# Kernel optimization log

Hardware: AMD Instinct MI355X
Metric: run time of the kernel (lower is better)

The kernel has to match this reference:

```python
"""Hybrid parallel-branch decoder trunk: DEPTH post-norm (DeepNorm) layers.

Each layer reads the residual stream x (B, S, D) and applies ONE combined input
projection whose columns are partitioned among four parallel branches plus the
merge gates:
  A: causal multi-scale pooling mixer (windows 2/4/8/16, cumulative-sum form)
  B: gated linear attention (GLA, low-rank data-dependent decay, chunked)
  C: sliding-window (128) grouped-query attention with per-head sinks and
     partial rotary (first quarter of each head, theta 500000), banded blocks
  D: cross-attention (4 heads) into 256 memory tokens mem (B, 256, D)
Each branch output is multiplied by its own SiLU gate path, projected to D,
scaled by a per-channel sigmoid merge gate, summed, passed through one output
projection, and x <- LayerNorm(alpha * x + out).
Inputs: x (B,S,D) f32, mem (B,256,D) f32, positions (B,S) int32, weights.
Output: (B, S, D).
"""
import jax, jax.numpy as jnp
from jax import lax
import numpy as np

D_MODEL = 4096
BATCH = 2
SEQ = 4096
DEPTH = 2

MEM_LEN = 256
N_BRANCH = 4
BRANCH_WIDTH = D_MODEL // 4
POOL_WINDOWS = (2, 4, 8, 16)
POOL_GROUP = BRANCH_WIDTH // 4
GLA_HEADS = 4
GLA_DK = BRANCH_WIDTH // 2
GLA_DV = BRANCH_WIDTH
GLA_HEAD_DK = GLA_DK // GLA_HEADS
GLA_HEAD_DV = GLA_DV // GLA_HEADS
GLA_RANK = 16
GLA_TAU = 16.0
GLA_CHUNK = 64
SWA_HEAD_DIM = 64
SWA_Q_HEADS = BRANCH_WIDTH // SWA_HEAD_DIM
SWA_KV_HEADS = SWA_Q_HEADS // 8
SWA_GROUP = SWA_Q_HEADS // SWA_KV_HEADS
SWA_KV_WIDTH = SWA_KV_HEADS * SWA_HEAD_DIM
WINDOW = 128
SWA_BLOCK = 128
ROPE_THETA = 500000.0
ROPE_DIM = SWA_HEAD_DIM // 4
XA_HEADS = 4
XA_HEAD_DIM = BRANCH_WIDTH // XA_HEADS
LN_EPS = 1e-5
DEEPNORM_ALPHA = (2 * DEPTH) ** 0.25
DEEPNORM_BETA = (8 * DEPTH) ** -0.25

IN_SPLITS = (
    BRANCH_WIDTH, BRANCH_WIDTH,
    GLA_DK, GLA_DK, GLA_DV, GLA_DV, GLA_RANK,
    BRANCH_WIDTH, SWA_KV_WIDTH, SWA_KV_WIDTH, BRANCH_WIDTH,
    BRANCH_WIDTH, BRANCH_WIDTH,
    N_BRANCH * D_MODEL,
)
D_IN = sum(IN_SPLITS)


def _split_points():
    return [int(v) for v in np.cumsum(IN_SPLITS)[:-1]]


def layer_norm(x, g, b):
    xf = x.astype(jnp.float32)
    mu = jnp.mean(xf, axis=-1, keepdims=True)
    var = jnp.mean(jnp.square(xf - mu), axis=-1, keepdims=True)
    y = (xf - mu) * lax.rsqrt(var + LN_EPS) * g.astype(jnp.float32) + b.astype(jnp.float32)
    return y.astype(x.dtype)


def rope_partial(x, positions):
    half = ROPE_DIM // 2
    inv_freq = ROPE_THETA ** (-jnp.arange(0, ROPE_DIM, 2, dtype=jnp.float32) / ROPE_DIM)
    ang = positions.astype(jnp.float32)[:, :, None] * inv_freq
    cos = jnp.cos(ang)[:, :, None, :]
    sin = jnp.sin(ang)[:, :, None, :]
    xf = x.astype(jnp.float32)
    x1, x2, rest = xf[..., :half], xf[..., half:ROPE_DIM], xf[..., ROPE_DIM:]
    out = jnp.concatenate([x1 * cos - x2 * sin, x2 * cos + x1 * sin, rest], axis=-1)
    return out.astype(x.dtype)


def pool_mixer(u, w_pool, pool_scale):
    S = u.shape[1]
    t = jnp.arange(S)
    outs = []
    for gi, w in enumerate(POOL_WINDOWS):
        ug = u[..., gi * POOL_GROUP:(gi + 1) * POOL_GROUP].astype(jnp.float32)
        c = jnp.cumsum(ug, axis=1)
        c_lag = jnp.pad(c, ((0, 0), (w, 0), (0, 0)))[:, :S]
        cnt = jnp.minimum(t + 1, w).astype(jnp.float32)[None, :, None]
        pooled = (c - c_lag) / cnt - ug
        outs.append(jnp.einsum('bsc,cd->bsd', pooled.astype(u.dtype), w_pool[gi]))
    return jnp.concatenate(outs, axis=-1) * pool_scale


def gla_mixer(q, k, v, lr, w_gla_up, b_gla, gla_norm):
    B, S, _ = q.shape
    C = GLA_CHUNK
    n = S // C
    log_a = jax.nn.log_sigmoid((lr @ w_gla_up + b_gla).astype(jnp.float32)) / GLA_TAU

    def to_chunks(a, hd):
        return a.astype(jnp.float32).reshape(B, n, C, GLA_HEADS, hd).transpose(1, 0, 3, 2, 4)

    qc = to_chunks(q, GLA_HEAD_DK) * (GLA_HEAD_DK ** -0.5)
    kc = to_chunks(k, GLA_HEAD_DK)
    vc = to_chunks(v, GLA_HEAD_DV)
    gc = to_chunks(log_a, GLA_HEAD_DK)
    tri = jnp.tril(jnp.ones((C, C), dtype=bool))

    def step(state, inp):
        qb, kb, vb, gb = inp
        b = jnp.cumsum(gb, axis=2)
        o_inter = jnp.einsum('bhcd,bhde->bhce', qb * jnp.exp(b), state)
        diff = b[:, :, :, None, :] - b[:, :, None, :, :]
        diff = jnp.where(tri[None, None, :, :, None], diff, -jnp.inf)
        attn = jnp.sum(qb[:, :, :, None, :] * kb[:, :, None, :, :] * jnp.exp(diff), axis=-1)
        o_intra = jnp.einsum('bhij,bhje->bhie', attn, vb)
        b_last = b[:, :, -1:, :]
        k_dec = kb * jnp.exp(b_last - b)
        state = jnp.exp(b_last[:, :, 0, :])[..., None] * state + jnp.einsum('bhcd,bhce->bhde', k_dec, vb)
        return state, o_inter + o_intra

    state0 = jnp.zeros((B, GLA_HEADS, GLA_HEAD_DK, GLA_HEAD_DV), jnp.float32)
    _, o = lax.scan(step, state0, (qc, kc, vc, gc))
    o = o.transpose(1, 0, 3, 2, 4).reshape(B, S, GLA_HEADS, GLA_HEAD_DV)
    o = o * lax.rsqrt(jnp.mean(jnp.square(o), axis=-1, keepdims=True) + LN_EPS)
    o = o.reshape(B, S, GLA_DV) * gla_norm.astype(jnp.float32)
    return o.astype(q.dtype)


def swa_mixer(q, k, v, positions, sinks):
    B, S, _ = q.shape
    nb = S // SWA_BLOCK
    q = rope_partial(q.reshape(B, S, SWA_Q_HEADS, SWA_HEAD_DIM), positions) * (SWA_HEAD_DIM ** -0.5)
    k = rope_partial(k.reshape(B, S, SWA_KV_HEADS, SWA_HEAD_DIM), positions)
    v = v.reshape(B, S, SWA_KV_HEADS, SWA_HEAD_DIM)
    qb = q.reshape(B, nb, SWA_BLOCK, SWA_KV_HEADS, SWA_GROUP, SWA_HEAD_DIM)

    def band(a):
        ap = jnp.pad(a, ((0, 0), (SWA_BLOCK, 0), (0, 0), (0, 0)))
        ap = ap.reshape(B, nb + 1, SWA_BLOCK, SWA_KV_HEADS, SWA_HEAD_DIM)
        return jnp.concatenate([ap[:, :-1], ap[:, 1:]], axis=2)

    kb, vb = band(k), band(v)
    s = jnp.einsum('bnqkgd,bnskd->bnkgqs', qb, kb).astype(jnp.float32)
    qi = jnp.arange(SWA_BLOCK)
    sj = jnp.arange(2 * SWA_BLOCK)
    blk = jnp.arange(nb)
    diff = qi[:, None] + SWA_BLOCK - sj[None, :]
    key_abs = blk[:, None] * SWA_BLOCK - SWA_BLOCK + sj[None, :]
    valid = ((diff >= 0) & (diff < WINDOW))[None, :, :] & (key_abs >= 0)[:, None, :]
    s = jnp.where(valid[None, :, None, None, :, :], s, -jnp.inf)
    sink = sinks.astype(jnp.float32).reshape(SWA_KV_HEADS, SWA_GROUP)[None, None, :, :, None, None]
    sink = jnp.broadcast_to(sink, s.shape[:-1] + (1,))
    p = jax.nn.softmax(jnp.concatenate([s, sink], axis=-1), axis=-1)[..., :-1]
    o = jnp.einsum('bnkgqs,bnskd->bnqkgd', p.astype(vb.dtype), vb)
    return o.reshape(B, S, BRANCH_WIDTH)


def mem_attn(q, mem, w_mem_kv):
    B, S, _ = q.shape
    M = mem.shape[1]
    mkv = mem @ w_mem_kv
    mk = mkv[..., :BRANCH_WIDTH].reshape(B, M, XA_HEADS, XA_HEAD_DIM)
    mv = mkv[..., BRANCH_WIDTH:].reshape(B, M, XA_HEADS, XA_HEAD_DIM)
    qh = q.reshape(B, S, XA_HEADS, XA_HEAD_DIM)
    s = jnp.einsum('bshd,bmhd->bhsm', qh, mk).astype(jnp.float32) * (XA_HEAD_DIM ** -0.5)
    p = jax.nn.softmax(s, axis=-1)
    o = jnp.einsum('bhsm,bmhd->bshd', p.astype(mv.dtype), mv)
    return o.reshape(B, S, BRANCH_WIDTH)


def hybrid_layer(x, mem, positions, w_in, w_pool, pool_scale, w_gla_up, b_gla, gla_norm,
                 sinks, w_mem_kv, w_branch, w_out, ln_g, ln_b):
    h = x @ w_in
    (pool_u, pool_g, gq, gk, gv, gg, glr, sq, sk, sv, sg, xq, xg, mg) = jnp.split(h, _split_points(), axis=-1)
    o_pool = pool_mixer(pool_u, w_pool, pool_scale) * jax.nn.silu(pool_g)
    o_gla = gla_mixer(gq, gk, gv, glr, w_gla_up, b_gla, gla_norm) * jax.nn.silu(gg)
    o_swa = swa_mixer(sq, sk, sv, positions, sinks) * jax.nn.silu(sg)
    o_mem = mem_attn(xq, mem, w_mem_kv) * jax.nn.silu(xg)
    branches = (o_pool, o_gla, o_swa, o_mem)
    y = None
    for bi in range(N_BRANCH):
        gate = jax.nn.sigmoid(mg[..., bi * D_MODEL:(bi + 1) * D_MODEL])
        term = gate * (branches[bi] @ w_branch[bi])
        y = term if y is None else y + term
    out = y @ w_out
    return layer_norm(DEEPNORM_ALPHA * x + out, ln_g, ln_b)


def setup_inputs(seed: int = 0) -> dict:
    key = jax.random.key(seed)
    ks = jax.random.split(key, 16)
    f32 = jnp.float32
    x = jax.random.normal(ks[0], (BATCH, SEQ, D_MODEL), f32)
    mem = jax.random.normal(ks[1], (BATCH, MEM_LEN, D_MODEL), f32)
    offset = jax.random.randint(ks[2], (BATCH, 1), 0, 1024, dtype=jnp.int32)
    positions = (offset + jnp.arange(SEQ, dtype=jnp.int32)[None, :]).astype(jnp.int32)
    w_in = jax.random.normal(ks[3], (DEPTH, D_MODEL, D_IN), f32) * D_MODEL ** -0.5
    w_pool = jax.random.normal(ks[4], (DEPTH, len(POOL_WINDOWS), POOL_GROUP, POOL_GROUP), f32) * POOL_GROUP ** -0.5
    pool_scale = 1.0 + 0.02 * jax.random.normal(ks[5], (DEPTH, BRANCH_WIDTH), f32)
    w_gla_up = jax.random.normal(ks[6], (DEPTH, GLA_RANK, GLA_DK), f32) * GLA_RANK ** -0.5
    b_gla = 0.01 * jax.random.normal(ks[7], (DEPTH, GLA_DK), f32)
    gla_norm = 1.0 + 0.02 * jax.random.normal(ks[8], (DEPTH, GLA_DV), f32)
    sinks = 0.5 * jax.random.normal(ks[9], (DEPTH, SWA_Q_HEADS), f32)
    w_mem_kv = jax.random.normal(ks[10], (DEPTH, D_MODEL, 2 * BRANCH_WIDTH), f32) * D_MODEL ** -0.5
    w_branch = jax.random.normal(ks[11], (DEPTH, N_BRANCH, BRANCH_WIDTH, D_MODEL), f32) * (BRANCH_WIDTH ** -0.5 * DEEPNORM_BETA)
    w_out = jax.random.normal(ks[12], (DEPTH, D_MODEL, D_MODEL), f32) * (D_MODEL ** -0.5 * DEEPNORM_BETA)
    ln_g = 1.0 + 0.02 * jax.random.normal(ks[13], (DEPTH, D_MODEL), f32)
    ln_b = 0.02 * jax.random.normal(ks[14], (DEPTH, D_MODEL), f32)
    return {"x": x, "mem": mem, "positions": positions, "w_in": w_in, "w_pool": w_pool,
            "pool_scale": pool_scale, "w_gla_up": w_gla_up, "b_gla": b_gla, "gla_norm": gla_norm,
            "sinks": sinks, "w_mem_kv": w_mem_kv, "w_branch": w_branch, "w_out": w_out,
            "ln_g": ln_g, "ln_b": ln_b}


def reference(x, mem, positions, w_in, w_pool, pool_scale, w_gla_up, b_gla, gla_norm,
              sinks, w_mem_kv, w_branch, w_out, ln_g, ln_b):
    for l in range(DEPTH):
        x = hybrid_layer(x, mem, positions, w_in[l], w_pool[l], pool_scale[l], w_gla_up[l],
                         b_gla[l], gla_norm[l], sinks[l], w_mem_kv[l], w_branch[l], w_out[l],
                         ln_g[l], ln_b[l])
    return x
```

## Files before the change

kernel.hip:

```cpp
#include <hip/hip_runtime.h>
#include <cstdio>
#include <cstdint>

#ifndef F8ASM1
#define F8ASM1 0
#endif
#ifndef F8NB
#define F8NB 1
#endif
#ifndef MK_PER_PHASE
#define MK_PER_PHASE 0
#endif

#define DI __device__ __forceinline__
#define LAS __attribute__((address_space(3)))
#define GAS __attribute__((address_space(1)))
typedef unsigned short bf16;
typedef short bf16x8 __attribute__((ext_vector_type(8)));
typedef short s16x4 __attribute__((ext_vector_type(4)));
typedef short v4i16_t __attribute__((ext_vector_type(4)));
typedef float f32x4 __attribute__((ext_vector_type(4)));
typedef float f32x2 __attribute__((ext_vector_type(2)));
typedef unsigned u32x4 __attribute__((ext_vector_type(4)));
typedef unsigned u32x2 __attribute__((ext_vector_type(2)));
// ... 376 lines not shown
        for (int ai = 0; ai < 2; ++ai)
#pragma unroll
            for (int m = 0; m < 4; ++m) { const f32x4 v0 = y[ai][m][0], v1 = y[ai][m][1];
                u32x4 w; w.x = cvt_pk_bf16(v0[0], v0[1]); w.y = cvt_pk_bf16(v0[2], v0[3]); w.z = cvt_pk_bf16(v1[0], v1[1]); w.w = cvt_pk_bf16(v1[2], v1[3]);
                *(u32x4*)(Y + (size_t)(row0 + ai * 128 + m * 16) * DM + col0) = w; }
    }
};
struct SchedInProj {
    int G, c, n_extra; const char *XB, *WT, *MEMB, *WKV;
    static constexpr int NM = 32, NN = 38, NU = NM * NN;
    static constexpr size_t TSTEP = (size_t)256 * 4096 * 2;
    DI bool next(int i, pg8::Unit& u) const {
        const long L = (long)i * G + c;
        if (L < NU) { pg8::static_tile((int)L, NM, NN, u.pm, u.pn); if (u.pn == 37) u.pn = 101; u.gi = 0; return true; }
        const int e = (int)(L - NU); if (e >= n_extra) return false;
        const int lx = e >> 4, r = e & 15;
        if (r < 8) { u.pm = r >> 2; u.pn = r & 3; u.gi = 1 + 2 * lx; } else { u.pm = (r - 8) >> 1; u.pn = (r - 8) & 1; u.gi = 2 + 2 * lx; }
        return true;
    }
    DI const char* abase(const pg8::Unit& u) const {
        if (u.gi == 0) return XB + (size_t)u.pm * TSTEP;
        const int lx = (u.gi - 1) >> 1, w = (u.gi - 1) & 1;
        return w == 0 ? MEMB + (size_t)u.pm * TSTEP : WKV + (size_t)lx * 2048 * 4096 * 2 + (size_t)(1024 + u.pm * 256) * 4096 * 2;
    }
    DI const char* bbase(const pg8::Unit& u) const {
        if (u.gi == 0) return WT + (size_t)u.pn * TSTEP;
        const int lx = (u.gi - 1) >> 1, w = (u.gi - 1) & 1;
        return w == 0 ? WKV + (size_t)lx * 2048 * 4096 * 2 + (size_t)u.pn * TSTEP : MEMB + (size_t)u.pn * TSTEP;
    }
};

DI int win_src_col(int n) { return n < 5120 ? n : (n < C_LR ? n + 16 : (n < C_LR + 16 ? n - C_LR + 5120 : -1)); }
template <bool WIN> DI void transpose_item(const float* W, size_t ldw, bf16* WT, size_t ldt, int k0, int n0, int kd0, LAS float* scr, int lane) {
    const int nn = lane & 31; int sc = n0 + nn; if (WIN) sc = win_src_col(sc);
    const float* src = W + (size_t)(k0 + (lane >> 5)) * ldw + (sc < 0 ? 0 : sc);
    float v[32];
#pragma unroll
    for (int i = 0; i < 32; ++i) v[i] = src[(size_t)(2 * i) * ldw];
#pragma unroll
    for (int i = 0; i < 32; ++i) scr[(2 * i + (lane >> 5)) * 33 + nn] = (sc < 0) ? 0.f : v[i];
    LDS_WAIT();
    const int c = lane & 7;
#pragma unroll
    for (int j = 0; j < 4; ++j) { const int n = (lane >> 3) + 8 * j; const LAS float* s = scr + (8 * c) * 33 + n;
        u32x4 o; o.x = pk2(s[0 * 33], s[1 * 33]); o.y = pk2(s[2 * 33], s[3 * 33]); o.z = pk2(s[4 * 33], s[5 * 33]); o.w = pk2(s[6 * 33], s[7 * 33]);
        *(u32x4*)(WT + (size_t)(n0 + n) * ldt + kd0 + 8 * c) = o; }
    LDS_WAIT();
}
DI void transpose_item_f8(const float* W, size_t ldw, unsigned char* WT, size_t ldt, int k0, int n0, LAS float* scr, int lane) {
    const int nn = lane & 31; const int sc = win_src_col(n0 + nn);
    const float* src = W + (size_t)(k0 + (lane >> 5)) * ldw + sc;
#pragma unroll
    for (int h = 0; h < 2; ++h) {
        float v[32];
#pragma unroll
        for (int i = 0; i < 32; ++i) v[i] = src[(size_t)(64 * h + 2 * i) * ldw];
#pragma unroll
        for (int i = 0; i < 32; ++i) scr[(64 * h + 2 * i + (lane >> 5)) * 33 + nn] = v[i] * W8_SCALE;
    }
    LDS_WAIT();
    const int c = lane & 7;
#pragma unroll
    for (int j = 0; j < 4; ++j) { const int n = (lane >> 3) + 8 * j; const LAS float* s = scr + (16 * c) * 33 + n;
        u32x4 o; o.x = pk4_fp8(s[0 * 33], s[1 * 33], s[2 * 33], s[3 * 33]); o.y = pk4_fp8(s[4 * 33], s[5 * 33], s[6 * 33], s[7 * 33]);
        o.z = pk4_fp8(s[8 * 33], s[9 * 33], s[10 * 33], s[11 * 33]); o.w = pk4_fp8(s[12 * 33], s[13 * 33], s[14 * 33], s[15 * 33]);
        *(u32x4*)(WT + (size_t)(n0 - C_MG + n) * ldt + k0 + 16 * c) = o; }
    LDS_WAIT();
}
DI void prologue(const Frame& F, const float* x, const float* mem, const int* pos, const float* w_in, const float* w_pool, const float* w_mem_kv, const float* w_branch, const float* w_out) {
    LAS float* scr = (LAS float*)(F.lds + F.wave * 17408);
    const int gw = F.wg * NWAVES + F.wave, NGW = F.G * NWAVES, lane = F.lane;
    constexpr int I_IN = 64 * (NH / 32), I_KV = 64 * 64, I_BR = 16 * 128, I_OUT = 64 * 128, I_PL = 4 * 8;
    constexpr int NITEMS = 2 * I_IN + 2 * I_KV + 8 * I_BR + 2 * I_OUT + 8 * I_PL;
    for (int it = gw; it < NITEMS; it += NGW) {
        int r = it;
        if (r < 2 * I_IN) { const int l = r / I_IN; r -= l * I_IN; const int nb = r >> 6, kb = r & 63;
            if (nb * 32 >= C_MG && nb * 32 < C_LR) { if ((kb & 1) == 0) transpose_item_f8(w_in + (size_t)l * 4096 * D_IN, D_IN, wsp<unsigned char>(F, WS_W8) + (size_t)l * 16384 * 4096, 4096, kb * 64, nb * 32, scr, lane); }
            else transpose_item<true>(w_in + (size_t)l * 4096 * D_IN, D_IN, wsp<bf16>(F, WS_WINT) + (size_t)l * NH * 4096, 4096, kb * 64, nb * 32, kb * 64, scr, lane);
            continue; }
        r -= 2 * I_IN;
        if (r < 2 * I_KV) { const int l = r / I_KV; r -= l * I_KV; const int nb = r >> 6, kb = r & 63;
            transpose_item<false>(w_mem_kv + (size_t)l * 4096 * 2048, 2048, wsp<bf16>(F, WS_WMKVT) + (size_t)l * 2048 * 4096, 4096, kb * 64, nb * 32, kb * 64, scr, lane); continue; }
        r -= 2 * I_KV;
        if (r < 8 * I_BR) { const int lb = r / I_BR; r -= lb * I_BR; const int l = lb >> 2, bi = lb & 3; const int nb = r >> 4, kb = r & 15;
            transpose_item<false>(w_branch + (size_t)lb * 1024 * 4096, 4096, wsp<bf16>(F, WS_WBRT) + (size_t)l * 4096 * 4096, 4096, kb * 64, nb * 32, bi * 1024 + kb * 64, scr, lane); continue; }
        r -= 8 * I_BR;
        if (r < 2 * I_OUT) { const int l = r / I_OUT; r -= l * I_OUT; const int nb = r >> 6, kb = r & 63;
            transpose_item<false>(w_out + (size_t)l * 4096 * 4096, 4096, wsp<bf16>(F, WS_WOUTT) + (size_t)l * 4096 * 4096, 4096, kb * 64, nb * 32, kb * 64, scr, lane); continue; }
        r -= 2 * I_OUT;
        { const int lg = r / I_PL; r -= lg * I_PL; const int nb = r >> 2, kb = r & 3;
            transpose_item<false>(w_pool + (size_t)lg * 256 * 256, 256, wsp<bf16>(F, WS_WPOOLT) + (size_t)lg * 256 * 256, 256, kb * 64, nb * 32, kb * 64, scr, lane); }
// ... 34 lines not shown
#pragma unroll
      for (int r = 0; r < 16; ++r) w[r] = w_gla_up[(size_t)l * 16 * 512 + r * 512 + h * 128 + d];
      const float bg = b_gla[l * 512 + h * 128 + d]; float run = 0.f;
      for (int jj = 0; jj < 16; ++jj) { const int j = sg * 16 + jj; float z = bg;
#pragma unroll
          for (int r = 0; r < 16; ++r) z += lrs[j * 16 + r] * w[r];
          run += logsigmoid_f(z) * (1.0f / 16.0f); bcs[j * 128 + d] = run; }
      seg[sg * 128 + d] = run; }
    __syncthreads();
    { float pre = 0.f;
      for (int s = 0; s < sg; ++s) pre += seg[s * 128 + d];
      float* GB = wsp<float>(F, WS_GB);
      for (int jj = 0; jj < 16; ++jj) { const int j = sg * 16 + jj; const float v = bcs[j * 128 + d] + pre; bcs[j * 128 + d] = v; GB[(size_t)(t0 + j) * 512 + h * 128 + d] = v; }
      if (sg == 3) wsp<float>(F, WS_DEC)[(size_t)unit * 128 + d] = expf(bcs[63 * 128 + d]); }
    __syncthreads();
    for (int p = tid; p < 64 * 16; p += NTHR) { const int j = p >> 4, ch = p & 15; const u32x4 w = *(const u32x4*)(H + (size_t)(t0 + j) * NH + C_GK + h * 128 + 8 * ch); float f[8]; unpack8(w, f);
#pragma unroll
        for (int i = 0; i < 8; ++i) f[i] *= fexp(bcs[63 * 128 + 8 * ch + i] - bcs[j * 128 + 8 * ch + i]);
        *(LAS u32x4*)(kds + j * LDK + 8 * ch) = pack8(f); }
    __syncthreads();
    f32x4 acc[2][8];
#pragma unroll
    for (int a = 0; a < 2; ++a)
#pragma unroll
        for (int n = 0; n < 8; ++n) acc[a][n] = (f32x4){0.f, 0.f, 0.f, 0.f};
#pragma unroll
    for (int ks = 0; ks < 2; ++ks) {
        bf16x8 af[2];
#pragma unroll
        for (int a = 0; a < 2; ++a) af[a] = frag_tr(vs, LDV, 32 * ks, 32 * wave + 16 * a, lane);
#pragma unroll
        for (int n = 0; n < 8; ++n) { const bf16x8 bfr = frag_tr(kds, LDK, 32 * ks, 16 * n, lane);
#pragma unroll
            for (int a = 0; a < 2; ++a) acc[a][n] = mma16(af[a], bfr, acc[a][n]); }
    }
    float* U = wsp<float>(F, WS_GU) + (size_t)unit * 256 * 128;
#pragma unroll
    for (int a = 0; a < 2; ++a)
#pragma unroll
        for (int n = 0; n < 8; ++n)
#pragma unroll
            for (int r = 0; r < 4; ++r) U[(size_t)(32 * wave + 16 * a + 4 * (lane >> 4) + r) * 128 + 16 * n + (lane & 15)] = acc[a][n][r];
}

DI void gla_scan(const Frame& F) {
    const float* U = wsp<float>(F, WS_GU); const float* DEC = wsp<float>(F, WS_DEC); unsigned* S = wsp<unsigned>(F, WS_GS);
    const int gt = F.wg * NTHR + F.tid, GT = F.G * NTHR;
    for (int it = gt; it < 8 * 256 * 64; it += GT) {
        const int bh = it >> 14, r = it & 16383, e = r >> 6, dp = r & 63;
        float s0 = 0.f, s1 = 0.f;
#pragma unroll 8
        for (int c = 0; c < 64; ++c) { const size_t un = (size_t)bh * 64 + c; const size_t o = (un * 256 + e) * 128 + 2 * dp;
            const f32x2 u = *(const f32x2*)(U + o); const f32x2 dc = *(const f32x2*)(DEC + un * 128 + 2 * dp);
            S[o >> 1] = pk2(s0, s1); s0 = dc.x * s0 + u.x; s1 = dc.y * s1 + u.y; }
    }
}

DI void gla_c_unit(const Frame& F, int l, int unit, const float* gla_norm) {
    const int bh = unit >> 6, c = unit & 63, b = bh >> 2, h = bh & 3, t0 = b * SEQ + c * 64, tid = F.tid, lane = F.lane, wave = F.wave;
    const bf16* H = wsp<bf16>(F, WS_H);
    LAS bf16* qs = (LAS bf16*)(F.lds);
    LAS bf16* ks = (LAS bf16*)(F.lds + 17408);
    LAS bf16* vs = (LAS bf16*)(F.lds + 34816);
    LAS bf16* ps = (LAS bf16*)(F.lds + 68608);
    LAS float* red = (LAS float*)(F.lds + 77824);
    constexpr int LDK = 136, LDV = 264, LDP = 72;
    __syncthreads();
    const float* GB = wsp<float>(F, WS_GB);
    for (int p = tid; p < 64 * 16; p += NTHR) { const int j = p >> 4, ch = p & 15;
        const u32x4 qw = *(const u32x4*)(H + (size_t)(t0 + j) * NH + C_GQ + h * 128 + 8 * ch); const u32x4 kw = *(const u32x4*)(H + (size_t)(t0 + j) * NH + C_GK + h * 128 + 8 * ch);
        const f32x4 b0 = *(const f32x4*)(GB + (size_t)(t0 + j) * 512 + h * 128 + 8 * ch), b1 = *(const f32x4*)(GB + (size_t)(t0 + j) * 512 + h * 128 + 8 * ch + 4);
        float q[8], k[8]; unpack8(qw, q); unpack8(kw, k); const float bb[8] = {b0.x, b0.y, b0.z, b0.w, b1.x, b1.y, b1.z, b1.w};
#pragma unroll
        for (int i = 0; i < 8; ++i) { const float eb = fexp(bb[i]); q[i] *= eb * 0.08838834764831845f; k[i] *= fexp(-bb[i]); }
        *(LAS u32x4*)(qs + j * LDK + 8 * ch) = pack8(q); *(LAS u32x4*)(ks + j * LDK + 8 * ch) = pack8(k); }
// ... 37 lines not shown
#pragma unroll
        for (int a = 0; a < 2; ++a)
#pragma unroll
            for (int r = 0; r < 4; ++r) s += acc[a][n][r] * acc[a][n][r];
        s += __shfl_xor(s, 16); s += __shfl_xor(s, 32);
        if (lane < 16) red[wave * 64 + 16 * n + lane] = s; }
    __syncthreads();
    bf16* OB = wsp<bf16>(F, WS_OB);
#pragma unroll
    for (int n = 0; n < 4; ++n) { const int i = 16 * n + (lane & 15); float tot = 0.f;
#pragma unroll
        for (int w = 0; w < 8; ++w) tot += red[w * 64 + i];
        const float rs = 1.0f / sqrtf(tot * (1.0f / 256.0f) + LN_EPS);
#pragma unroll
        for (int a = 0; a < 2; ++a) { const int e = 32 * wave + 16 * a + 4 * (lane >> 4);
            const f32x4 gn = *(const f32x4*)(gla_norm + l * 1024 + h * 256 + e);
            const u32x2 gw = *(const u32x2*)(H + (size_t)(t0 + i) * NH + C_GG + h * 256 + e);
            const float g0 = bf2f(gw.x & 0xffffu), g1 = bf2f(gw.x >> 16), g2 = bf2f(gw.y & 0xffffu), g3 = bf2f(gw.y >> 16);
            u32x2 o; o.x = pk2(acc[a][n][0] * rs * gn.x * g0, acc[a][n][1] * rs * gn.y * g1); o.y = pk2(acc[a][n][2] * rs * gn.z * g2, acc[a][n][3] * rs * gn.w * g3);
            *(u32x2*)(OB + (size_t)(t0 + i) * DM + 1024 + h * 256 + e) = o; } }
}

DI void pool_unit(const Frame& F, int l, int unit, const float* pool_scale) {
    const int gi = unit & 3, tt = unit >> 2, t0 = tt * 64, tid = F.tid, lane = F.lane, wave = F.wave, w = 2 << gi;
    const bf16* H = wsp<bf16>(F, WS_H);
    LAS bf16* pl = (LAS bf16*)(F.lds);
    constexpr int LDP = 264;
    __syncthreads();
    for (int p = tid; p < 64 * 32; p += NTHR) { const int j = p >> 5, ch = p & 31, t = t0 + j, ts = t & (SEQ - 1);
        const int cnt = (ts + 1 < w) ? ts + 1 : w; float a[8];
#pragma unroll
        for (int i = 0; i < 8; ++i) a[i] = 0.f;
        float u0[8];
        for (int s = 0; s < cnt; ++s) { const u32x4 x = *(const u32x4*)(H + (size_t)(t - s) * NH + C_PU + gi * 256 + 8 * ch); float f[8]; unpack8(x, f);
#pragma unroll
            for (int i = 0; i < 8; ++i) { a[i] += f[i]; if (s == 0) u0[i] = f[i]; } }
        const float ic = 1.0f / (float)cnt;
#pragma unroll
        for (int i = 0; i < 8; ++i) a[i] = a[i] * ic - u0[i];
        *(LAS u32x4*)(pl + j * LDP + 8 * ch) = pack8(a); }
    __syncthreads();
    const bf16* WP = wsp<bf16>(F, WS_WPOOLT) + (size_t)(l * 4 + gi) * 256 * 256;
    f32x4 acc[2][4];
#pragma unroll
    for (int a = 0; a < 2; ++a)
#pragma unroll
        for (int n = 0; n < 4; ++n) acc[a][n] = (f32x4){0.f, 0.f, 0.f, 0.f};
#pragma unroll 2
    for (int kk = 0; kk < 8; ++kk) { bf16x8 af[2];
#pragma unroll
        for (int a = 0; a < 2; ++a) af[a] = frag_glb(WP, 256, 32 * wave + 16 * a, 32 * kk, lane);
#pragma unroll
        for (int n = 0; n < 4; ++n) { const bf16x8 bp = frag_lds(pl, LDP, 16 * n, 32 * kk, lane);
#pragma unroll
            for (int a = 0; a < 2; ++a) acc[a][n] = mma16(af[a], bp, acc[a][n]); } }
    bf16* OB = wsp<bf16>(F, WS_OB);
#pragma unroll
    for (int n = 0; n < 4; ++n) { const int t = t0 + 16 * n + (lane & 15);
#pragma unroll
        for (int a = 0; a < 2; ++a) { const int dd = gi * 256 + 32 * wave + 16 * a + 4 * (lane >> 4);
            const f32x4 sc = *(const f32x4*)(pool_scale + l * 1024 + dd);
            const u32x2 gw = *(const u32x2*)(H + (size_t)t * NH + C_PG + dd);
            const float g0 = bf2f(gw.x & 0xffffu), g1 = bf2f(gw.x >> 16), g2 = bf2f(gw.y & 0xffffu), g3 = bf2f(gw.y >> 16);
            u32x2 o; o.x = pk2(acc[a][n][0] * sc.x * g0, acc[a][n][1] * sc.y * g1); o.y = pk2(acc[a][n][2] * sc.z * g2, acc[a][n][3] * sc.w * g3);
            *(u32x2*)(OB + (size_t)t * DM + dd) = o; } }
}

DI void swa_unit(const Frame& F, int l, int unit, const float* sinks) {
    const int n = unit & 31, hq = (unit >> 5) & 15, b = unit >> 9, kvh = hq >> 3, tid = F.tid, lane = F.lane, wave = F.wave;
// ... 18 lines not shown
        *(LAS u32x4*)(qs + i * LD + 16 * ch) = pack8(o0); *(LAS u32x4*)(qs + i * LD + 16 * ch + 8) = pack8(o1); }
    for (int p = tid; p < 272 * 4; p += NTHR) { const int j = p >> 2, ch = p & 3; const bool ok = (j < 256) && (n > 0 || j >= 128);
        u32x4 k0 = (u32x4){0u, 0u, 0u, 0u}, k1 = k0, v0 = k0, v1 = k0;
        if (ok) { const bf16* ksrc = H + (size_t)(tk0 + j) * NH + C_SK + kvh * 64 + 16 * ch; const bf16* vsrc = H + (size_t)(tk0 + j) * NH + C_SV + kvh * 64 + 16 * ch;
            k0 = *(const u32x4*)ksrc; k1 = *(const u32x4*)(ksrc + 8); v0 = *(const u32x4*)vsrc; v1 = *(const u32x4*)(vsrc + 8);
            if (ch == 0) { float a[8], c[8]; unpack8(k0, a); unpack8(k1, c);
#pragma unroll
                for (int jj = 0; jj < 8; ++jj) { const f32x2 cs = RT[(size_t)(tk0 + j) * 8 + jj]; const float x1 = a[jj], x2 = c[jj]; a[jj] = x1 * cs.x - x2 * cs.y; c[jj] = x2 * cs.x + x1 * cs.y; }
                k0 = pack8(a); k1 = pack8(c); } }
        *(LAS u32x4*)(ks + j * LD + 16 * ch) = k0; *(LAS u32x4*)(ks + j * LD + 16 * ch + 8) = k1;
        *(LAS u32x4*)(vs + j * LD + 16 * ch) = v0; *(LAS u32x4*)(vs + j * LD + 16 * ch + 8) = v1; }
    __syncthreads();
    const int qi = 16 * wave + (lane & 15);
    bf16x8 qf[2];
#pragma unroll
    for (int s = 0; s < 2; ++s) qf[s] = frag_lds(qs, LD, 16 * wave, 32 * s, lane);
    f32x4 sc[10];
#pragma unroll
    for (int jt = 0; jt < 10; ++jt) { sc[jt] = (f32x4){0.f, 0.f, 0.f, 0.f};
#pragma unroll
        for (int s = 0; s < 2; ++s) sc[jt] = mma16(frag_lds(ks, LD, 16 * (wave + jt), 32 * s, lane), qf[s], sc[jt]); }
    const float sink = sinks[l * 16 + hq];
    float mx = sink;
#pragma unroll
    for (int jt = 0; jt < 10; ++jt)
#pragma unroll
        for (int r = 0; r < 4; ++r) { const int kj = 16 * (wave + jt) + 4 * (lane >> 4) + r; const bool ok = (kj > qi) && (kj <= qi + 128) && (n > 0 || kj >= 128);
            sc[jt][r] = ok ? sc[jt][r] : -INFINITY; mx = fmaxf(mx, sc[jt][r]); }
    mx = fmaxf(mx, __shfl_xor(mx, 16)); mx = fmaxf(mx, __shfl_xor(mx, 32));
    float sum = 0.f;
#pragma unroll
    for (int jt = 0; jt < 10; ++jt)
#pragma unroll
        for (int r = 0; r < 4; ++r) { const float p = expf(sc[jt][r] - mx); sc[jt][r] = p; sum += p; }
    sum += __shfl_xor(sum, 16); sum += __shfl_xor(sum, 32);
    const float inv = 1.0f / (sum + expf(sink - mx));
#pragma unroll
    for (int jt = 0; jt < 10; ++jt) { u32x2 o; o.x = pk2(sc[jt][0] * inv, sc[jt][1] * inv); o.y = pk2(sc[jt][2] * inv, sc[jt][3] * inv);
        *(LAS u32x2*)(pw + (lane & 15) * LDPW + 16 * jt + 4 * (lane >> 4)) = o; }
    LDS_WAIT();
    f32x4 oa[4];
#pragma unroll
    for (int dt = 0; dt < 4; ++dt) oa[dt] = (f32x4){0.f, 0.f, 0.f, 0.f};
#pragma unroll
    for (int s = 0; s < 5; ++s) { const bf16x8 pf = frag_lds(pw, LDPW, 0, 32 * s, lane);
#pragma unroll
        for (int dt = 0; dt < 4; ++dt) oa[dt] = mma16(frag_tr(vs, LD, 16 * wave + 32 * s, 16 * dt, lane), pf, oa[dt]); }
    bf16* OB = wsp<bf16>(F, WS_OB);
    { const int t = tq0 + qi;
#pragma unroll
      for (int dt = 0; dt < 4; ++dt) { const int dd = hq * 64 + 16 * dt + 4 * (lane >> 4);
          const u32x2 gw = *(const u32x2*)(H + (size_t)t * NH + C_SG + dd);
          const float g0 = bf2f(gw.x & 0xffffu), g1 = bf2f(gw.x >> 16), g2 = bf2f(gw.y & 0xffffu), g3 = bf2f(gw.y >> 16);
          u32x2 o; o.x = pk2(oa[dt][0] * g0, oa[dt][1] * g1); o.y = pk2(oa[dt][2] * g2, oa[dt][3] * g3);
          *(u32x2*)(OB + (size_t)t * DM + 2048 + dd) = o; } }
}

DI void mem_unit(const Frame& F, int l, int unit) {
    const int n = unit & 31, hx = (unit >> 5) & 3, b = unit >> 7, lane = F.lane, wave = F.wave, tid = F.tid;
    const int tq0 = b * SEQ + n * 128 + 16 * wave;
    const bf16* H = wsp<bf16>(F, WS_H);
    const bf16* MK = wsp<bf16>(F, WS_MK) + (size_t)l * 512 * 1024 + (size_t)b * 256 * 1024 + hx * 256;
    const bf16* MVT = wsp<bf16>(F, WS_MVT) + (size_t)l * 1024 * 512 + (size_t)hx * 256 * 512 + b * 256;
    constexpr int LDI = 264;
    LAS bf16* img = (LAS bf16*)(F.lds);
    __syncthreads();
#pragma unroll 4
    for (int p = tid; p < 256 * 32; p += NTHR) { const int r = p >> 5, ch = p & 31; *(LAS u32x4*)(img + r * LDI + 8 * ch) = *(const u32x4*)(MK + (size_t)r * 1024 + 8 * ch); }
    bf16x8 qf[8];
// ... 13 lines not shown
    for (int p = tid; p < 256 * 32; p += NTHR) { const int r = p >> 5, ch = p & 31; *(LAS u32x4*)(img + r * LDI + 8 * ch) = *(const u32x4*)(MVT + (size_t)r * 512 + 8 * ch); }
    float mx = -INFINITY;
#pragma unroll
    for (int jt = 0; jt < 16; ++jt)
#pragma unroll
        for (int r = 0; r < 4; ++r) { sc[jt][r] *= 0.0625f; mx = fmaxf(mx, sc[jt][r]); }
    mx = fmaxf(mx, __shfl_xor(mx, 16)); mx = fmaxf(mx, __shfl_xor(mx, 32));
    float sum = 0.f;
#pragma unroll
    for (int jt = 0; jt < 16; ++jt)
#pragma unroll
        for (int r = 0; r < 4; ++r) { const float p = __builtin_amdgcn_exp2f((sc[jt][r] - mx) * 1.44269504089f); sc[jt][r] = p; sum += p; }
    sum += __shfl_xor(sum, 16); sum += __shfl_xor(sum, 32);
    const float inv = 1.0f / sum;
    bf16x8 pb[8];
#pragma unroll
    for (int s = 0; s < 8; ++s) { u32x4 w; w.x = pk2(sc[2 * s][0] * inv, sc[2 * s][1] * inv); w.y = pk2(sc[2 * s][2] * inv, sc[2 * s][3] * inv);
        w.z = pk2(sc[2 * s + 1][0] * inv, sc[2 * s + 1][1] * inv); w.w = pk2(sc[2 * s + 1][2] * inv, sc[2 * s + 1][3] * inv); pb[s] = __builtin_bit_cast(bf16x8, w); }
    __syncthreads();
    bf16* OB = wsp<bf16>(F, WS_OB); const int t = tq0 + (lane & 15);
    const LAS bf16* arow = img + (lane & 15) * LDI + 4 * (lane >> 4);
#pragma unroll 4
    for (int dt = 0; dt < 16; ++dt) { f32x4 oa = (f32x4){0.f, 0.f, 0.f, 0.f};
#pragma unroll
        for (int s = 0; s < 8; ++s) { const u32x2 lo = *(const LAS u32x2*)(arow + 16 * dt * LDI + 32 * s), hi = *(const LAS u32x2*)(arow + 16 * dt * LDI + 32 * s + 16);
            const u32x4 av = (u32x4){lo.x, lo.y, hi.x, hi.y};
            oa = mma16(__builtin_bit_cast(bf16x8, av), pb[s], oa); }
        __builtin_amdgcn_sched_barrier(0);
        const int dd = hx * 256 + 16 * dt + 4 * (lane >> 4);
        const u32x2 gw = *(const u32x2*)(H + (size_t)t * NH + C_XG + dd);
        const float g0 = bf2f(gw.x & 0xffffu), g1 = bf2f(gw.x >> 16), g2 = bf2f(gw.y & 0xffffu), g3 = bf2f(gw.y >> 16);
        u32x2 o; o.x = pk2(oa[0] * g0, oa[1] * g1); o.y = pk2(oa[2] * g2, oa[3] * g3);
        *(u32x2*)(OB + (size_t)t * DM + 3072 + dd) = o; }
}

DI void ln_phase(const Frame& F, int l, const float* ln_g, const float* ln_b) {
    const int gw = F.wg * NWAVES + F.wave, NGW = F.G * NWAVES, lane = F.lane;
    const float* g = ln_g + l * DM; const float* bb = ln_b + l * DM;
    for (int m = gw; m < MTOK; m += NGW) {
        f32x4* row = (f32x4*)(F.out + (size_t)m * DM) + lane; const f32x4* zrow = (const f32x4*)(wsp<float>(F, WS_Z) + (size_t)m * DM) + lane;
        f32x4 v[16]; float s = 0.f;
#pragma unroll
        for (int j = 0; j < 16; ++j) { v[j] = zrow[64 * j]; s += (v[j].x + v[j].y) + (v[j].z + v[j].w); }
        const float mean = wave_sum(s) * (1.f / DM); float s2 = 0.f;
#pragma unroll
        for (int j = 0; j < 16; ++j) { v[j] = v[j] - mean; s2 += (v[j].x * v[j].x + v[j].y * v[j].y) + (v[j].z * v[j].z + v[j].w * v[j].w); }
        const float rstd = 1.f / sqrtf(wave_sum(s2) * (1.f / DM) + LN_EPS);
        u32x2* xb = (u32x2*)(wsp<bf16>(F, WS_XB) + (size_t)m * DM) + lane; unsigned* x8 = (unsigned*)(wsp<unsigned char>(F, WS_X8) + (size_t)m * DM) + lane;
#pragma unroll
        for (int j = 0; j < 16; ++j) { const f32x4 gg = *((const f32x4*)g + lane + 64 * j), be = *((const f32x4*)bb + lane + 64 * j);
            const f32x4 o = v[j] * rstd * gg + be; row[64 * j] = o;
            if (l + 1 < DEPTH) { u32x2 w; w.x = pk2(o.x, o.y); w.y = pk2(o.z, o.w); xb[64 * j] = w; x8[64 * j] = pk4_fp8(o.x * X8_SCALE, o.y * X8_SCALE, o.z * X8_SCALE, o.w * X8_SCALE); } }
    }
}

struct Args { const void* in[15]; float* out; unsigned char* ws; int ph_lo, ph_hi; };
constexpr int PH_PER_LAYER = 7, N_PHASES = 1 + PH_PER_LAYER * DEPTH;
#define IN(k) (lo <= (k) && (k) < hi)
#ifndef PH_MASK
#define PH_MASK 0xffff
#endif
#define PHM(b) ((PH_MASK >> (b)) & 1)
#ifndef REP_MASK
#define REP_MASK 0
#endif
#define REPS(b) (((REP_MASK >> (b)) & 1) ? 2 : 1)
#define SEAM(k) do { if (IN(k) && IN((k) + 1)) xcd_barrier(bar); } while (0)
template <int l> DI void layer_body(const Frame& F, const Args& args, const int lo, const int hi, const XcdBarrier& bar) {
        const int p0 = 1 + PH_PER_LAYER * l;
        if (PHM(1) && IN(p0)) { {
            SchedInProj S; S.G = F.G; S.c = F.wg; S.n_extra = (l == 0) ? 32 : 0; S.XB = (const char*)(F.ws + WS_XB); S.WT = (const char*)(F.ws + WS_WINT) + (size_t)l * NH * 4096 * 2;
            S.MEMB = (const char*)(F.ws + WS_MEMB); S.WKV = (const char*)(F.ws + WS_WMKVT);
            EpiH E{wsp<bf16>(F, WS_H), wsp<bf16>(F, WS_MK), wsp<bf16>(F, WS_MVT)};
            pg8::gemm_phase<EpiH, SchedInProj, 2, true>(F.lds, 4096, S, E);
            pg8::SchedStatic S8; S8.nM = 32; S8.nN = 64 * (2 / F8NB); S8.G = F.G; S8.c = F.wg; S8.A = (const char*)(F.ws + WS_X8); S8.B = (const char*)(F.ws + WS_W8) + (size_t)l * 16384 * 4096;
            S8.astep = (size_t)256 * 4096; S8.bstep = (size_t)(128 * F8NB) * 4096;
            EpiMG<F8NB> E8{wsp<bf16>(F, WS_H)};
            pg8::gemm_phase<EpiMG<F8NB>, pg8::SchedStatic, F8NB, (F8NB == 2), true>(F.lds, 2048, S8, E8);
        }
        if (REPS(1) == 2) {
            SchedInProj S; S.G = F.G; S.c = F.wg; S.n_extra = (l == 0) ? 32 : 0; S.XB = (const char*)(F.ws + WS_XB); S.WT = (const char*)(F.ws + WS_WINT) + (size_t)l * NH * 4096 * 2;
            S.MEMB = (const char*)(F.ws + WS_MEMB); S.WKV = (const char*)(F.ws + WS_WMKVT);
            EpiH E{wsp<bf16>(F, WS_H), wsp<bf16>(F, WS_MK), wsp<bf16>(F, WS_MVT)};
            pg8::gemm_phase<EpiH, SchedInProj, 2, true>(F.lds, 4096, S, E);
            pg8::SchedStatic S8; S8.nM = 32; S8.nN = 64 * (2 / F8NB); S8.G = F.G; S8.c = F.wg; S8.A = (const char*)(F.ws + WS_X8); S8.B = (const char*)(F.ws + WS_W8) + (size_t)l * 16384 * 4096;
            S8.astep = (size_t)256 * 4096; S8.bstep = (size_t)(128 * F8NB) * 4096;
            EpiMG<F8NB> E8{wsp<bf16>(F, WS_H)};
            pg8::gemm_phase<EpiMG<F8NB>, pg8::SchedStatic, F8NB, (F8NB == 2), true>(F.lds, 2048, S8, E8);
        } }
        SEAM(p0);
        if (PHM(2) && IN(p0 + 1)) for (int rep = 0; rep < REPS(2); ++rep) { for (int u = F.wg; u < 512; u += F.G) gla_a_unit(F, l, u, (const float*)args.in[6], (const float*)args.in[7]); }
        SEAM(p0 + 1);
        if (PHM(3) && IN(p0 + 2)) for (int rep = 0; rep < REPS(3); ++rep) { gla_scan(F); }
        SEAM(p0 + 2);
        if (PHM(4) && IN(p0 + 3)) for (int rep = 0; rep < REPS(4); ++rep) {
            for (int r2 = 0; r2 < REPS(8); ++r2) for (int u = F.wg; u < 512; u += F.G) gla_c_unit(F, l, u, (const float*)args.in[8]);
            for (int r2 = 0; r2 < REPS(9); ++r2) for (int u = F.wg; u < 512; u += F.G) pool_unit(F, l, u, (const float*)args.in[5]);
            for (int r2 = 0; r2 < REPS(10); ++r2) for (int u = F.wg; u < 1024; u += F.G) swa_unit(F, l, u, (const float*)args.in[9]);
            for (int r2 = 0; r2 < REPS(11); ++r2) for (int u = F.wg; u < 256; u += F.G) mem_unit(F, l, u);
            __syncthreads();
        }
        SEAM(p0 + 3);
        if (PHM(5) && IN(p0 + 4)) { {
            pg8::SchedStatic S; S.nM = 32; S.nN = 32; S.G = F.G; S.c = F.wg; S.A = (const char*)(F.ws + WS_OB); S.B = (const char*)(F.ws + WS_WBRT) + (size_t)l * 4096 * 4096 * 2;
            S.astep = (size_t)256 * 4096 * 2; S.bstep = (size_t)128 * 4096 * 2;
            EpiGate E{wsp<bf16>(F, WS_H), wsp<bf16>(F, WS_YB)};
            pg8::gemm_phase<EpiGate, pg8::SchedStatic, 1, false>(F.lds, 4096, S, E);
        }
        if (REPS(5) == 2) {
            pg8::SchedStatic S; S.nM = 32; S.nN = 32; S.G = F.G; S.c = F.wg; S.A = (const char*)(F.ws + WS_OB); S.B = (const char*)(F.ws + WS_WBRT) + (size_t)l * 4096 * 4096 * 2;
            S.astep = (size_t)256 * 4096 * 2; S.bstep = (size_t)128 * 4096 * 2;
            EpiGate E{wsp<bf16>(F, WS_H), wsp<bf16>(F, WS_YB)};
            pg8::gemm_phase<EpiGate, pg8::SchedStatic, 1, false>(F.lds, 4096, S, E);
        } }
        SEAM(p0 + 4);
        if (PHM(6) && IN(p0 + 5)) { {
            pg8::SchedStatic S; S.nM = 32; S.nN = 16; S.G = F.G; S.c = F.wg; S.A = (const char*)(F.ws + WS_YB); S.B = (const char*)(F.ws + WS_WOUTT) + (size_t)l * 4096 * 4096 * 2;
            S.astep = (size_t)256 * 4096 * 2; S.bstep = (size_t)256 * 4096 * 2;
            EpiRes E{l == 0 ? (const float*)args.in[0] : (const float*)F.out, wsp<float>(F, WS_Z)};
            pg8::gemm_phase<EpiRes, pg8::SchedStatic, 2, true>(F.lds, 4096, S, E);
        }
        if (REPS(6) == 2) {
            pg8::SchedStatic S; S.nM = 32; S.nN = 16; S.G = F.G; S.c = F.wg; S.A = (const char*)(F.ws + WS_YB); S.B = (const char*)(F.ws + WS_WOUTT) + (size_t)l * 4096 * 4096 * 2;
            S.astep = (size_t)256 * 4096 * 2; S.bstep = (size_t)256 * 4096 * 2;
            EpiRes E{l == 0 ? (const float*)args.in[0] : (const float*)F.out, wsp<float>(F, WS_Z)};
            pg8::gemm_phase<EpiRes, pg8::SchedStatic, 2, true>(F.lds, 4096, S, E);
        } }
        SEAM(p0 + 5);
        if (PHM(7) && IN(p0 + 6)) for (int rep = 0; rep < REPS(7); ++rep) { ln_phase(F, l, (const float*)args.in[13], (const float*)args.in[14]); }
        SEAM(p0 + 6);
}
// ... 48 lines not shown
```

Measured before the change: 4.279 ms.

## Vectorize weight transposes, unroll pool window loop, add naive debug branch paths

Weight transpose prologue now loads float4 rows instead of scalar strided loads. GLA chunk-state stores become f32x4 by swapping MMA operand order. The pooling window loop is fully unrolled with a predicated weight, and SWA softmax uses fast exp instead of expf. Naive reference implementations of each branch are added behind a NAIVE_MASK debug macro that is off by default, plus two extra barriers between branch phases.

```diff
diff --git a/kernel.hip b/kernel.hip
--- a/kernel.hip
+++ b/kernel.hip
@@ -432,13 +432,13 @@
 
 DI int win_src_col(int n) { return n < 5120 ? n : (n < C_LR ? n + 16 : (n < C_LR + 16 ? n - C_LR + 5120 : -1)); }
 template <bool WIN> DI void transpose_item(const float* W, size_t ldw, bf16* WT, size_t ldt, int k0, int n0, int kd0, LAS float* scr, int lane) {
-    const int nn = lane & 31; int sc = n0 + nn; if (WIN) sc = win_src_col(sc);
-    const float* src = W + (size_t)(k0 + (lane >> 5)) * ldw + (sc < 0 ? 0 : sc);
-    float v[32];
-#pragma unroll
-    for (int i = 0; i < 32; ++i) v[i] = src[(size_t)(2 * i) * ldw];
-#pragma unroll
-    for (int i = 0; i < 32; ++i) scr[(2 * i + (lane >> 5)) * 33 + nn] = (sc < 0) ? 0.f : v[i];
+    const int kr = lane >> 3, nc = lane & 7; int sc = n0 + 4 * nc; if (WIN) sc = win_src_col(sc);
+    const float* src = W + (size_t)(k0 + kr) * ldw + (sc < 0 ? 0 : sc);
+    f32x4 v[8];
+#pragma unroll
+    for (int i = 0; i < 8; ++i) v[i] = *(const f32x4*)(src + (size_t)(8 * i) * ldw);
+#pragma unroll
+    for (int i = 0; i < 8; ++i) { LAS float* d = scr + (8 * i + kr) * 33 + 4 * nc; const f32x4 x = (sc < 0) ? (f32x4){0.f, 0.f, 0.f, 0.f} : v[i]; d[0] = x.x; d[1] = x.y; d[2] = x.z; d[3] = x.w; }
     LDS_WAIT();
     const int c = lane & 7;
 #pragma unroll
@@ -448,15 +448,15 @@
     LDS_WAIT();
 }
 DI void transpose_item_f8(const float* W, size_t ldw, unsigned char* WT, size_t ldt, int k0, int n0, LAS float* scr, int lane) {
-    const int nn = lane & 31; const int sc = win_src_col(n0 + nn);
-    const float* src = W + (size_t)(k0 + (lane >> 5)) * ldw + sc;
+    const int kr = lane >> 3, nc = lane & 7; const int sc = win_src_col(n0 + 4 * nc);
+    const float* src = W + (size_t)(k0 + kr) * ldw + sc;
 #pragma unroll
     for (int h = 0; h < 2; ++h) {
-        float v[32];
-#pragma unroll
-        for (int i = 0; i < 32; ++i) v[i] = src[(size_t)(64 * h + 2 * i) * ldw];
-#pragma unroll
-        for (int i = 0; i < 32; ++i) scr[(64 * h + 2 * i + (lane >> 5)) * 33 + nn] = v[i] * W8_SCALE;
+        f32x4 v[8];
+#pragma unroll
+        for (int i = 0; i < 8; ++i) v[i] = *(const f32x4*)(src + (size_t)(64 * h + 8 * i) * ldw);
+#pragma unroll
+        for (int i = 0; i < 8; ++i) { LAS float* d = scr + (64 * h + 8 * i + kr) * 33 + 4 * nc; d[0] = v[i].x * W8_SCALE; d[1] = v[i].y * W8_SCALE; d[2] = v[i].z * W8_SCALE; d[3] = v[i].w * W8_SCALE; }
     }
     LDS_WAIT();
     const int c = lane & 7;
@@ -557,15 +557,13 @@
 #pragma unroll
         for (int n = 0; n < 8; ++n) { const bf16x8 bfr = frag_tr(kds, LDK, 32 * ks, 16 * n, lane);
 #pragma unroll
-            for (int a = 0; a < 2; ++a) acc[a][n] = mma16(af[a], bfr, acc[a][n]); }
+            for (int a = 0; a < 2; ++a) acc[a][n] = mma16(bfr, af[a], acc[a][n]); }
     }
     float* U = wsp<float>(F, WS_GU) + (size_t)unit * 256 * 128;
 #pragma unroll
     for (int a = 0; a < 2; ++a)
 #pragma unroll
-        for (int n = 0; n < 8; ++n)
-#pragma unroll
-            for (int r = 0; r < 4; ++r) U[(size_t)(32 * wave + 16 * a + 4 * (lane >> 4) + r) * 128 + 16 * n + (lane & 15)] = acc[a][n][r];
+        for (int n = 0; n < 8; ++n) *(f32x4*)(U + (size_t)(32 * wave + 16 * a + (lane & 15)) * 128 + 16 * n + 4 * (lane >> 4)) = acc[a][n];
 }
 
 DI void gla_scan(const Frame& F) {
@@ -669,9 +667,15 @@
 #pragma unroll
         for (int i = 0; i < 8; ++i) a[i] = 0.f;
         float u0[8];
-        for (int s = 0; s < cnt; ++s) { const u32x4 x = *(const u32x4*)(H + (size_t)(t - s) * NH + C_PU + gi * 256 + 8 * ch); float f[8]; unpack8(x, f);
-#pragma unroll
-            for (int i = 0; i < 8; ++i) { a[i] += f[i]; if (s == 0) u0[i] = f[i]; } }
+        const bf16* hp = H + (size_t)t * NH + C_PU + gi * 256 + 8 * ch;
+        { float f[8]; unpack8(*(const u32x4*)hp, f);
+#pragma unroll
+          for (int i = 0; i < 8; ++i) { a[i] = f[i]; u0[i] = f[i]; } }
+#pragma unroll
+        for (int s = 1; s < 16; ++s) if (s < w) { const int sb = (s < cnt) ? s : 0;
+            const u32x4 x = *(const u32x4*)(hp - (size_t)sb * NH); float f[8]; unpack8(x, f); const float wgt = (s < cnt) ? 1.f : 0.f;
+#pragma unroll
+            for (int i = 0; i < 8; ++i) a[i] += wgt * f[i]; }
         const float ic = 1.0f / (float)cnt;
 #pragma unroll
         for (int i = 0; i < 8; ++i) a[i] = a[i] * ic - u0[i];
@@ -756,9 +760,9 @@
 #pragma unroll
     for (int jt = 0; jt < 10; ++jt)
 #pragma unroll
-        for (int r = 0; r < 4; ++r) { const float p = expf(sc[jt][r] - mx); sc[jt][r] = p; sum += p; }
+        for (int r = 0; r < 4; ++r) { const float p = fexp(sc[jt][r] - mx); sc[jt][r] = p; sum += p; }
     sum += __shfl_xor(sum, 16); sum += __shfl_xor(sum, 32);
-    const float inv = 1.0f / (sum + expf(sink - mx));
+    const float inv = 1.0f / (sum + fexp(sink - mx));
 #pragma unroll
     for (int jt = 0; jt < 10; ++jt) { u32x2 o; o.x = pk2(sc[jt][0] * inv, sc[jt][1] * inv); o.y = pk2(sc[jt][2] * inv, sc[jt][3] * inv);
         *(LAS u32x2*)(pw + (lane & 15) * LDPW + 16 * jt + 4 * (lane >> 4)) = o; }
@@ -838,6 +842,97 @@
         const float g0 = bf2f(gw.x & 0xffffu), g1 = bf2f(gw.x >> 16), g2 = bf2f(gw.y & 0xffffu), g3 = bf2f(gw.y >> 16);
         u32x2 o; o.x = pk2(oa[0] * g0, oa[1] * g1); o.y = pk2(oa[2] * g2, oa[3] * g3);
         *(u32x2*)(OB + (size_t)t * DM + 3072 + dd) = o; }
+}
+
+#ifndef NAIVE_MASK
+#define NAIVE_MASK 0
+#endif
+DI float Hf(const bf16* H, size_t row, int col) { return bf2f(H[row * NH + col]); }
+DI void naive_mem(const Frame& F, int l) {
+    const bf16* H = wsp<bf16>(F, WS_H); bf16* OB = wsp<bf16>(F, WS_OB);
+    LAS float* qs = (LAS float*)(F.lds) + F.wave * 512; LAS float* ps = qs + 256;
+    const int gw = F.wg * NWAVES + F.wave, NGW = F.G * NWAVES, lane = F.lane;
+    for (int it = gw; it < MTOK * 4; it += NGW) {
+        const int t = it >> 2, hx = it & 3, b = t / SEQ;
+        const bf16* MK = wsp<bf16>(F, WS_MK) + (size_t)l * 512 * 1024 + (size_t)b * 256 * 1024 + hx * 256;
+        const bf16* MVT = wsp<bf16>(F, WS_MVT) + (size_t)l * 1024 * 512 + (size_t)hx * 256 * 512 + b * 256;
+        for (int i = 0; i < 4; ++i) qs[lane + 64 * i] = Hf(H, t, C_XQ + hx * 256 + lane + 64 * i);
+        LDS_WAIT();
+        float sc[4]; float mx = -INFINITY;
+        for (int i = 0; i < 4; ++i) { const int j = lane + 64 * i; float a = 0.f; for (int d = 0; d < 256; ++d) a += qs[d] * bf2f(MK[(size_t)j * 1024 + d]); sc[i] = a * 0.0625f; mx = fmaxf(mx, sc[i]); }
+        for (int o = 1; o < 64; o <<= 1) mx = fmaxf(mx, __shfl_xor(mx, o));
+        float sum = 0.f; for (int i = 0; i < 4; ++i) { sc[i] = expf(sc[i] - mx); sum += sc[i]; }
+        sum = wave_sum(sum);
+        for (int i = 0; i < 4; ++i) ps[lane + 64 * i] = sc[i] / sum;
+        LDS_WAIT();
+        for (int i = 0; i < 4; ++i) { const int d = lane + 64 * i; float a = 0.f; for (int j = 0; j < 256; ++j) a += ps[j] * bf2f(MVT[(size_t)d * 512 + j]);
+            OB[(size_t)t * DM + 3072 + hx * 256 + d] = (bf16)f2bf(a * Hf(H, t, C_XG + hx * 256 + d)); }
+        LDS_WAIT();
+    }
+}
+DI void naive_swa(const Frame& F, int l, const float* sinks) {
+    const bf16* H = wsp<bf16>(F, WS_H); bf16* OB = wsp<bf16>(F, WS_OB); const f32x2* RT = wsp<f32x2>(F, WS_ROPE);
+    LAS float* qs = (LAS float*)(F.lds) + F.wave * 256; LAS float* ps = qs + 64;
+    const int gw = F.wg * NWAVES + F.wave, NGW = F.G * NWAVES, lane = F.lane;
+    for (int it = gw; it < MTOK * 16; it += NGW) {
+        const int t = it >> 4, hq = it & 15, kvh = hq >> 3, ts = t & (SEQ - 1);
+        { float x = Hf(H, t, C_SQ + hq * 64 + lane);
+          if (lane < 16) { const int i = lane & 7; const float x1 = Hf(H, t, C_SQ + hq * 64 + i), x2 = Hf(H, t, C_SQ + hq * 64 + 8 + i); const f32x2 cs = RT[(size_t)t * 8 + i];
+              x = (lane < 8) ? x1 * cs.x - x2 * cs.y : x2 * cs.x + x1 * cs.y; }
+          qs[lane] = x * 0.125f; }
+        LDS_WAIT();
+        float sc[2]; const float sink = sinks[l * 16 + hq]; float mx = sink;
+        for (int i = 0; i < 2; ++i) { const int back = lane + 64 * i; sc[i] = -INFINITY;
+            if (back <= ts) { const int tk = t - back; float a = 0.f;
+                for (int d = 0; d < 64; ++d) { float kv = Hf(H, tk, C_SK + kvh * 64 + d);
+                    if (d < 16) { const int ii = d & 7; const float x1 = Hf(H, tk, C_SK + kvh * 64 + ii), x2 = Hf(H, tk, C_SK + kvh * 64 + 8 + ii); const f32x2 cs = RT[(size_t)tk * 8 + ii];
+                        kv = (d < 8) ? x1 * cs.x - x2 * cs.y : x2 * cs.x + x1 * cs.y; }
+                    a += qs[d] * kv; }
+                sc[i] = a; }
+            mx = fmaxf(mx, sc[i]); }
+        for (int o = 1; o < 64; o <<= 1) mx = fmaxf(mx, __shfl_xor(mx, o));
+        float sum = 0.f; for (int i = 0; i < 2; ++i) { sc[i] = expf(sc[i] - mx); sum += sc[i]; }
+        sum = wave_sum(sum) + expf(sink - mx);
+        for (int i = 0; i < 2; ++i) ps[lane + 64 * i] = sc[i] / sum;
+        LDS_WAIT();
+        { float a = 0.f; const int nk = (ts + 1 < 128) ? ts + 1 : 128;
+          for (int back = 0; back < nk; ++back) a += ps[back] * Hf(H, t - back, C_SV + kvh * 64 + lane);
+          OB[(size_t)t * DM + 2048 + hq * 64 + lane] = (bf16)f2bf(a * Hf(H, t, C_SG + hq * 64 + lane)); }
+        LDS_WAIT();
+    }
+}
+DI void naive_pool(const Frame& F, int l, const float* w_pool, const float* pool_scale) {
+    const bf16* H = wsp<bf16>(F, WS_H); bf16* OB = wsp<bf16>(F, WS_OB); LAS float* pl = (LAS float*)(F.lds);
+    for (int unit = F.wg; unit < 512; unit += F.G) { const int gi = unit & 3, t0 = (unit >> 2) * 64, w = 2 << gi;
+        __syncthreads();
+        for (int p = F.tid; p < 64 * 256; p += NTHR) { const int j = p >> 8, c = p & 255, t = t0 + j, ts = t & (SEQ - 1); const int cnt = (ts + 1 < w) ? ts + 1 : w; float a = 0.f;
+            for (int s2 = 0; s2 < cnt; ++s2) a += Hf(H, t - s2, C_PU + gi * 256 + c);
+            pl[p] = a / (float)cnt - Hf(H, t, C_PU + gi * 256 + c); }
+        __syncthreads();
+        const float* W = w_pool + (size_t)(l * 4 + gi) * 256 * 256;
+        for (int o = F.tid; o < 64 * 256; o += NTHR) { const int j = o >> 8, d = o & 255; float a = 0.f; for (int c = 0; c < 256; ++c) a += pl[j * 256 + c] * W[c * 256 + d];
+            const int t = t0 + j; OB[(size_t)t * DM + gi * 256 + d] = (bf16)f2bf(a * pool_scale[l * 1024 + gi * 256 + d] * Hf(H, t, C_PG + gi * 256 + d)); } }
+}
+DI void naive_gla(const Frame& F, int l, const float* w_gla_up, const float* b_gla) {
+    const bf16* H = wsp<bf16>(F, WS_H); float* RAW = wsp<float>(F, WS_GU); LAS float* red = (LAS float*)(F.lds);
+    for (int unit = F.wg; unit < 64; unit += F.G) { const int bh = unit >> 3, es = unit & 7, b = bh >> 2, h = bh & 3, e = es * 32 + (F.tid & 31), dg = F.tid >> 5;
+        float S[8], wu[8][16], bg[8];
+        for (int i = 0; i < 8; ++i) { S[i] = 0.f; bg[i] = b_gla[l * 512 + h * 128 + 8 * dg + i]; for (int r = 0; r < 16; ++r) wu[i][r] = w_gla_up[(size_t)l * 16 * 512 + r * 512 + h * 128 + 8 * dg + i]; }
+        for (int ts = 0; ts < SEQ; ++ts) { const size_t t = (size_t)b * SEQ + ts; float lr[16]; for (int r = 0; r < 16; ++r) lr[r] = Hf(H, t, C_LR + r);
+            const float v = Hf(H, t, C_GV + h * 256 + e); float part = 0.f;
+            for (int i = 0; i < 8; ++i) { float z = bg[i]; for (int r = 0; r < 16; ++r) z += lr[r] * wu[i][r];
+                const float a = expf((fminf(z, 0.f) - log1pf(expf(-fabsf(z)))) * (1.0f / 16.0f));
+                S[i] = a * S[i] + Hf(H, t, C_GK + h * 128 + 8 * dg + i) * v; part += Hf(H, t, C_GQ + h * 128 + 8 * dg + i) * 0.08838834764831845f * S[i]; }
+            __syncthreads(); red[dg * 32 + (F.tid & 31)] = part; __syncthreads();
+            if (dg == 0) { float o = 0.f; for (int g = 0; g < 16; ++g) o += red[g * 32 + (F.tid & 31)]; RAW[t * 1024 + h * 256 + e] = o; } } }
+}
+DI void naive_gla_norm(const Frame& F, int l, const float* gla_norm) {
+    const bf16* H = wsp<bf16>(F, WS_H); bf16* OB = wsp<bf16>(F, WS_OB); const float* RAW = wsp<float>(F, WS_GU);
+    const int gw = F.wg * NWAVES + F.wave, NGW = F.G * NWAVES, lane = F.lane;
+    for (int it = gw; it < MTOK * 4; it += NGW) { const int t = it >> 2, h = it & 3; float o[4], ss = 0.f;
+        for (int i = 0; i < 4; ++i) { o[i] = RAW[(size_t)t * 1024 + h * 256 + lane + 64 * i]; ss += o[i] * o[i]; }
+        ss = wave_sum(ss); const float rs = 1.0f / sqrtf(ss * (1.0f / 256.0f) + LN_EPS);
+        for (int i = 0; i < 4; ++i) { const int e = lane + 64 * i; OB[(size_t)t * DM + 1024 + h * 256 + e] = (bf16)f2bf(o[i] * rs * gla_norm[l * 1024 + h * 256 + e] * Hf(H, t, C_GG + h * 256 + e)); } }
 }
 
 DI void ln_phase(const Frame& F, int l, const float* ln_g, const float* ln_b) {
@@ -895,14 +990,20 @@
             pg8::gemm_phase<EpiMG<F8NB>, pg8::SchedStatic, F8NB, (F8NB == 2), true>(F.lds, 2048, S8, E8);
         } }
         SEAM(p0);
-        if (PHM(2) && IN(p0 + 1)) for (int rep = 0; rep < REPS(2); ++rep) { for (int u = F.wg; u < 512; u += F.G) gla_a_unit(F, l, u, (const float*)args.in[6], (const float*)args.in[7]); }
+        if (PHM(2) && IN(p0 + 1)) for (int rep = 0; rep < REPS(2); ++rep) { if (NAIVE_MASK & 2) naive_gla(F, l, (const float*)args.in[6], (const float*)args.in[7]); else for (int u = F.wg; u < 512; u += F.G) gla_a_unit(F, l, u, (const float*)args.in[6], (const float*)args.in[7]); }
         SEAM(p0 + 1);
-        if (PHM(3) && IN(p0 + 2)) for (int rep = 0; rep < REPS(3); ++rep) { gla_scan(F); }
+        if (PHM(3) && IN(p0 + 2)) for (int rep = 0; rep < REPS(3); ++rep) { if (!(NAIVE_MASK & 2)) gla_scan(F); }
         SEAM(p0 + 2);
         if (PHM(4) && IN(p0 + 3)) for (int rep = 0; rep < REPS(4); ++rep) {
+            if (NAIVE_MASK & 2) naive_gla_norm(F, l, (const float*)args.in[8]); else
             for (int r2 = 0; r2 < REPS(8); ++r2) for (int u = F.wg; u < 512; u += F.G) gla_c_unit(F, l, u, (const float*)args.in[8]);
+            if (NAIVE_MASK & 1) naive_pool(F, l, (const float*)args.in[4], (const float*)args.in[5]); else
             for (int r2 = 0; r2 < REPS(9); ++r2) for (int u = F.wg; u < 512; u += F.G) pool_unit(F, l, u, (const float*)args.in[5]);
+            __syncthreads();
+            if (NAIVE_MASK & 4) naive_swa(F, l, (const float*)args.in[9]); else
             for (int r2 = 0; r2 < REPS(10); ++r2) for (int u = F.wg; u < 1024; u += F.G) swa_unit(F, l, u, (const float*)args.in[9]);
+            __syncthreads();
+            if (NAIVE_MASK & 8) naive_mem(F, l); else
             for (int r2 = 0; r2 < REPS(11); ++r2) for (int u = F.wg; u < 256; u += F.G) mem_unit(F, l, u);
             __syncthreads();
         }
```

New measurement: 4.271 ms. About the same (-0.2%).
